# Kernel optimization log

Measured on AMD Instinct MI355X. Metric: run time of the kernel, lower is better.

The kernel has to match this reference:

```python
"""One inference step of a 2-layer hybrid streaming encoder trunk (parallel head groups).

Each layer (sandwich RMSNorm around both sub-layers):
  h   = RMSNorm(x)
  z   = h @ w_in        (single combined projection, columns partitioned among head groups)
  GLA group   (4 heads, dk=64, dv=128): gated linear attention, low-rank forget gate,
              per-head RMSNorm, swish output gate
  RG-LRU group (512 channels, 8 diagonal blocks): width-4 causal depthwise conv, RG-LRU scan,
              gelu gate branch
  x   = x + RMSNorm(concat(gla_out, rglru_out) @ w_out)
  x   = x + RMSNorm(relu(RMSNorm(x) @ w_ff1)^2 @ w_ff2)

Inputs:
  x_prompt    (BATCH, SEQ, D_MODEL)           first frames of new streams (zero state)
  x_sample    (DEC_BATCH, DEC_SEQ, D_MODEL)   next frames of running streams
  state_gla   (DEPTH, DEC_BATCH, GLA_HEADS, GLA_DK, GLA_DV)   GLA matrix state
  state_rglru (DEPTH, DEC_BATCH, RG_WIDTH)                     RG-LRU hidden state
  state_conv  (DEPTH, DEC_BATCH, CONV_W-1, RG_WIDTH)           last 3 conv input rows
  weights (stacked over DEPTH)

Returns the tuple
  (y_prompt     (BATCH, SEQ, D_MODEL),
   y_sample     (DEC_BATCH, DEC_SEQ, D_MODEL),
   gla_prompt   (DEPTH, BATCH, GLA_HEADS, GLA_DK, GLA_DV),
   rglru_prompt (DEPTH, BATCH, RG_WIDTH),
   conv_prompt  (DEPTH, BATCH, CONV_W-1, RG_WIDTH),
   gla_sample   (DEPTH, DEC_BATCH, GLA_HEADS, GLA_DK, GLA_DV),
   rglru_sample (DEPTH, DEC_BATCH, RG_WIDTH),
   conv_sample  (DEPTH, DEC_BATCH, CONV_W-1, RG_WIDTH))
"""
import jax, jax.numpy as jnp
from jax import lax

D_MODEL = 1024
BATCH = 8
SEQ = 2048
DEPTH = 2
DEC_BATCH = 32
DEC_SEQ = 32

CHUNK = 64
GLA_HEADS = 4
GLA_DK = 64
GLA_DV = 128
GLA_QK = GLA_HEADS * GLA_DK
GLA_WIDTH = GLA_HEADS * GLA_DV
GLA_RANK = 16
GLA_TAU = 16.0
RG_WIDTH = D_MODEL - GLA_WIDTH
RG_BLOCKS = 8
RG_BLOCK = RG_WIDTH // RG_BLOCKS
RG_C = 8.0
CONV_W = 4
D_FF = 4 * D_MODEL
EPS = 1e-6
OFF_Q = 0
OFF_K = OFF_Q + GLA_QK
OFF_V = OFF_K + GLA_QK
OFF_G = OFF_V + GLA_WIDTH
OFF_LR = OFF_G + GLA_WIDTH
OFF_XR = OFF_LR + GLA_RANK
OFF_GR = OFF_XR + RG_WIDTH
D_IN = OFF_GR + RG_WIDTH


def rmsnorm(x, g):
    xf = x.astype(jnp.float32)
    y = xf * lax.rsqrt(jnp.mean(xf * xf, axis=-1, keepdims=True) + EPS) * g.astype(jnp.float32)
    return y.astype(x.dtype)


def gla_mix(q, k, v, log_a, S0):
    B, T = q.shape[0], q.shape[1]
    C = min(CHUNK, T)
    n = T // C

    def to_chunks(t):
        return t.reshape(B, n, C, GLA_HEADS, t.shape[-1]).transpose(1, 0, 3, 2, 4)

    causal = jnp.tril(jnp.ones((C, C), dtype=bool))[None, None, :, :, None]

    def step(S, inp):
        qc, kc, vc, lc = inp
        b = jnp.cumsum(lc, axis=2)
        o_inter = jnp.einsum('bhcd,bhde->bhce', qc * jnp.exp(b), S)
        diff = jnp.where(causal, b[:, :, :, None, :] - b[:, :, None, :, :], -jnp.inf)
        att = jnp.einsum('bhid,bhjd,bhijd->bhij', qc, kc, jnp.exp(diff))
        o = o_inter + jnp.einsum('bhij,bhje->bhie', att, vc)
        b_last = b[:, :, -1:, :]
        S_new = jnp.exp(b_last[:, :, 0, :])[..., None] * S + jnp.einsum(
            'bhcd,bhce->bhde', kc * jnp.exp(b_last - b), vc)
        return S_new, o

    S, o = lax.scan(step, S0, (to_chunks(q), to_chunks(k), to_chunks(v), to_chunks(log_a)))
    o = o.transpose(1, 0, 3, 2, 4).reshape(B, T, GLA_HEADS, GLA_DV)
    return o, S


def causal_conv(x, buf, w, b):
    T = x.shape[1]
    xp = jnp.concatenate([buf, x], axis=1)
    y = b + xp[:, 0:T] * w[0]
    for j in range(1, CONV_W):
        y = y + xp[:, j:j + T] * w[j]
    return y, xp[:, -(CONV_W - 1):]


def rg_lru(x, h0, wa, ba, wx, bx, lam):
    B, T = x.shape[0], x.shape[1]
    xb = x.reshape(B, T, RG_BLOCKS, RG_BLOCK)
    r = jax.nn.sigmoid(jnp.einsum('btgi,gij->btgj', xb, wa).reshape(B, T, RG_WIDTH) + ba)
    i = jax.nn.sigmoid(jnp.einsum('btgi,gij->btgj', xb, wx).reshape(B, T, RG_WIDTH) + bx)
    log_a = -RG_C * r * jax.nn.softplus(-lam)
    a = jnp.exp(log_a)
    u = jnp.sqrt(-jnp.expm1(2.0 * log_a)) * (i * x)
    u = u.at[:, 0].add(a[:, 0] * h0)

    def combine(left, right):
        a1, b1 = left
        a2, b2 = right
        return a1 * a2, a2 * b1 + b2

    _, h = lax.associative_scan(combine, (a, u), axis=1)
    return h, h[:, -1]


def layer(x, S0, h0, buf, g_pre_mix, w_in, w_lr2, b_lr, gla_norm, conv_w, conv_b,
          rg_wa, rg_ba, rg_wx, rg_bx, rg_lambda, w_out, g_post_mix, g_pre_ff, w_ff1, w_ff2,
          g_post_ff):
    B, T = x.shape[0], x.shape[1]
    f32 = jnp.float32
    z = rmsnorm(x, g_pre_mix) @ w_in
    q = z[..., OFF_Q:OFF_K].astype(f32).reshape(B, T, GLA_HEADS, GLA_DK) * (GLA_DK ** -0.5)
    k = z[..., OFF_K:OFF_V].astype(f32).reshape(B, T, GLA_HEADS, GLA_DK)
    v = z[..., OFF_V:OFF_G].astype(f32).reshape(B, T, GLA_HEADS, GLA_DV)
    g = z[..., OFF_G:OFF_LR].astype(f32)
    lr = z[..., OFF_LR:OFF_XR].astype(f32)
    xr = z[..., OFF_XR:OFF_GR].astype(f32)
    gr = z[..., OFF_GR:D_IN].astype(f32)

    log_a = (jax.nn.log_sigmoid(lr @ w_lr2.astype(f32) + b_lr.astype(f32)) / GLA_TAU).reshape(
        B, T, GLA_HEADS, GLA_DK)
    o, S = gla_mix(q, k, v, log_a, S0.astype(f32))
    o = o * lax.rsqrt(jnp.mean(o * o, axis=-1, keepdims=True) + EPS) * gla_norm.astype(f32)
    o = o.reshape(B, T, GLA_WIDTH) * jax.nn.silu(g)

    xc, buf_new = causal_conv(xr, buf.astype(f32), conv_w.astype(f32), conv_b.astype(f32))
    hr, h_last = rg_lru(xc, h0.astype(f32), rg_wa.astype(f32), rg_ba.astype(f32),
                        rg_wx.astype(f32), rg_bx.astype(f32), rg_lambda.astype(f32))
    yr = hr * jax.nn.gelu(gr)

    mix = jnp.concatenate([o, yr], axis=-1).astype(x.dtype) @ w_out
    x = x + rmsnorm(mix, g_post_mix)
    f = jnp.square(jax.nn.relu(rmsnorm(x, g_pre_ff) @ w_ff1)) @ w_ff2
    x = x + rmsnorm(f, g_post_ff)
    return x, S, h_last, buf_new


def setup_inputs(seed: int = 0) -> dict:
    key = jax.random.key(seed)
    ks = jax.random.split(key, 32)
    nrm = lambda i, shape, s: jax.random.normal(ks[i], shape, jnp.float32) * s
    a0 = jax.random.uniform(ks[20], (DEPTH, RG_WIDTH), jnp.float32, 0.9, 0.999)
    s0 = a0 ** (1.0 / RG_C)
    rg_lambda = jnp.log(s0) - jnp.log1p(-s0)
    return {
        'x_prompt': nrm(0, (BATCH, SEQ, D_MODEL), 1.0),
        'x_sample': nrm(1, (DEC_BATCH, DEC_SEQ, D_MODEL), 1.0),
        'state_gla': nrm(2, (DEPTH, DEC_BATCH, GLA_HEADS, GLA_DK, GLA_DV), 0.5),
        'state_rglru': nrm(3, (DEPTH, DEC_BATCH, RG_WIDTH), 0.5),
        'state_conv': nrm(4, (DEPTH, DEC_BATCH, CONV_W - 1, RG_WIDTH), 1.0),
        'g_pre_mix': 1.0 + nrm(5, (DEPTH, D_MODEL), 0.02),
        'w_in': nrm(6, (DEPTH, D_MODEL, D_IN), D_MODEL ** -0.5),
        'w_lr2': nrm(7, (DEPTH, GLA_RANK, GLA_QK), GLA_RANK ** -0.5),
        'b_lr': nrm(8, (DEPTH, GLA_QK), 0.1),
        'gla_norm': 1.0 + nrm(9, (DEPTH, GLA_DV), 0.02),
        'conv_w': nrm(10, (DEPTH, CONV_W, RG_WIDTH), CONV_W ** -0.5),
        'conv_b': nrm(11, (DEPTH, RG_WIDTH), 0.02),
        'rg_wa': nrm(12, (DEPTH, RG_BLOCKS, RG_BLOCK, RG_BLOCK), RG_BLOCK ** -0.5),
        'rg_ba': nrm(13, (DEPTH, RG_WIDTH), 0.1),
        'rg_wx': nrm(14, (DEPTH, RG_BLOCKS, RG_BLOCK, RG_BLOCK), RG_BLOCK ** -0.5),
        'rg_bx': nrm(15, (DEPTH, RG_WIDTH), 0.1),
        'rg_lambda': rg_lambda,
        'w_out': nrm(16, (DEPTH, D_MODEL, D_MODEL), D_MODEL ** -0.5),
        'g_post_mix': 1.0 + nrm(17, (DEPTH, D_MODEL), 0.02),
        'g_pre_ff': 1.0 + nrm(18, (DEPTH, D_MODEL), 0.02),
        'w_ff1': nrm(19, (DEPTH, D_MODEL, D_FF), D_MODEL ** -0.5),
        'w_ff2': nrm(21, (DEPTH, D_FF, D_MODEL), D_FF ** -0.5),
        'g_post_ff': 1.0 + nrm(22, (DEPTH, D_MODEL), 0.02),
    }


def reference(x_prompt, x_sample, state_gla, state_rglru, state_conv, g_pre_mix, w_in, w_lr2,
              b_lr, gla_norm, conv_w, conv_b, rg_wa, rg_ba, rg_wx, rg_bx, rg_lambda, w_out,
              g_post_mix, g_pre_ff, w_ff1, w_ff2, g_post_ff):
    f32 = jnp.float32
    xp = x_prompt
    xs = x_sample
    gla_p, rg_p, cv_p, gla_s, rg_s, cv_s = [], [], [], [], [], []
    for l in range(DEPTH):
        params = (g_pre_mix[l], w_in[l], w_lr2[l], b_lr[l], gla_norm[l], conv_w[l], conv_b[l],
                  rg_wa[l], rg_ba[l], rg_wx[l], rg_bx[l], rg_lambda[l], w_out[l], g_post_mix[l],
                  g_pre_ff[l], w_ff1[l], w_ff2[l], g_post_ff[l])
        xp, S, h, buf = layer(xp,
                              jnp.zeros((BATCH, GLA_HEADS, GLA_DK, GLA_DV), f32),
                              jnp.zeros((BATCH, RG_WIDTH), f32),
                              jnp.zeros((BATCH, CONV_W - 1, RG_WIDTH), f32),
                              *params)
        gla_p.append(S)
        rg_p.append(h)
        cv_p.append(buf)
        xs, S2, h2, buf2 = layer(xs, state_gla[l], state_rglru[l], state_conv[l], *params)
        gla_s.append(S2)
        rg_s.append(h2)
        cv_s.append(buf2)
    gla_prompt = jnp.stack(gla_p)
    rglru_prompt = jnp.stack(rg_p)
    conv_prompt = jnp.stack(cv_p)
    gla_sample = jnp.stack(gla_s)
    rglru_sample = jnp.stack(rg_s)
    conv_sample = jnp.stack(cv_s)
    return (xp, xs, gla_prompt, rglru_prompt, conv_prompt, gla_sample, rglru_sample, conv_sample)
```

## Files before the change

kernel.hip:

```cpp
#include <hip/hip_runtime.h>
#include <hip/hip_cooperative_groups.h>
#include <cstdio>
#include <cstdint>
namespace cg = cooperative_groups;
__device__ __forceinline__ int opaque_tid() { int t = threadIdx.x; asm volatile("" : "+v"(t)); return t; }
namespace pg8 {
#define PG8_LAS __attribute__((address_space(3)))
typedef unsigned short bf16_t;
typedef short bf16x8 __attribute__((ext_vector_type(8)));
typedef float f32x4 __attribute__((ext_vector_type(4)));
typedef unsigned u32x4 __attribute__((ext_vector_type(4)));
constexpr int BM = 256, BK = 64, HALF = 128, HTB = HALF * BK * 2  , STAGE_BYTES = 8 * HTB, NXCD = 8, WGM = 8;

__host__ __device__ __forceinline__ int lds_byte(int r, int c) { const int st = (r >> 4) * 2 + (c >> 5), rr = r & 15, cc = c & 31, ob = rr * 64 + cc * 2; return st * 1024 + (ob ^ (((ob >> 9) & 1) << 5)); }
__host__ __device__ __forceinline__ void stage_rc(int b, int& R, int& C) { const int st = b / 1024, sb = b % 1024, swz = sb ^ (((sb >> 9) & 1) << 5); R = (st >> 1) * 16 + swz / 64; C = (st & 1) * 32 + (swz % 64) / 2; }
__host__ __device__ __forceinline__ int perm32(int rho) { const int n = rho >> 4, i = rho & 15; return 8 * (i >> 2) + 4 * n + (i & 3); }

struct Unit { int pm, pn; };
struct Gemm { const bf16_t* A; const bf16_t* Bt; int M, N, K; };

struct StaticOrder {
    int nM, nN, nwg, G, c;
    __host__ __device__ void init(int M, int N, int G_, int c_) { nM = M / BM; nN = N / BM; nwg = nM * nN; G = G_; c = c_; }
    __host__ __device__ bool next(int i, Unit& u) const {
        const long L = (long)i * G + c; if (L >= nwg) return false;
        int wgid = (int)L; { const int q = nwg / NXCD, r = nwg % NXCD, xcd = wgid % NXCD, off = wgid / NXCD; wgid = (xcd < r ? xcd * (q + 1) : r * (q + 1) + (xcd - r) * q) + off; }
        const int nig = WGM * nN, gid = wgid / nig, fm = gid * WGM, gsz = (nM - fm) < WGM ? (nM - fm) : WGM;
        u.pm = fm + ((wgid % nig) % gsz); u.pn = (wgid % nig) / gsz; return true;
    }
    __device__ __forceinline__ void a_ready(const Unit&) const {}
    __device__ __forceinline__ void done(const Unit&) const {}
};

__device__ __forceinline__ unsigned cvt_pk_bf16(float lo, float hi) { unsigned r; asm volatile("v_cvt_pk_bf16_f32 %0, %1, %2" : "=v"(r) : "v"(lo), "v"(hi)); return r; }
template <int ACT> struct EpiBf16 {
    static constexpr bool PERM = true, AFTER_DRAIN = false;
    bf16_t* O; int ldc;
    __device__ __forceinline__ void operator()(const f32x4 (&acc)[2][2][4][2], const Unit& u, int wr, int wc, int fr, int fq) const {
        const int row0 = u.pm * BM + wr * 64 + fr; const int col0 = u.pn * BM + wc * 32 + 8 * fq;
#pragma unroll
        for (int ai = 0; ai < 2; ++ai)
#pragma unroll
            for (int m = 0; m < 4; ++m) { bf16_t* rowp = O + (size_t)(row0 + ai * HALF + m * 16) * ldc + col0;
#pragma unroll
                for (int bj = 0; bj < 2; ++bj) { f32x4 v0 = acc[ai][bj][m][0], v1 = acc[ai][bj][m][1];
                    if (ACT == 2) {
#pragma unroll
                        for (int e = 0; e < 4; ++e) { float a = fmaxf(v0[e], 0.f), b = fmaxf(v1[e], 0.f); v0[e] = a * a; v1[e] = b * b; }
                    }
                    u32x4 w; w.x = cvt_pk_bf16(v0[0], v0[1]); w.y = cvt_pk_bf16(v0[2], v0[3]); w.z = cvt_pk_bf16(v1[0], v1[1]); w.w = cvt_pk_bf16(v1[2], v1[3]);
                    *(u32x4*)(rowp + bj * HALF) = w; } }
    }
};

template <class Epi, class Sched, bool ALIGN_EPI = false, bool SP2 = false>
__device__ __forceinline__ void gemm_phase(PG8_LAS unsigned char* lds, const Gemm g, const Sched& S, const Epi& E) {
    const int tid = opaque_tid(), wid = __builtin_amdgcn_readfirstlane(tid >> 6), lane = tid & 63, wr = wid >> 2, wc = wid & 3, fr = lane & 15, fq = lane >> 4;
    const int K = g.K, nt = K / BK;
    unsigned voffA[2], voffB[2];
#pragma unroll
    for (int i = 0; i < 2; ++i) { int R, C; stage_rc(tid * 16 + i * 8192, R, C); const int Rb = Epi::PERM ? ((R & ~31) + perm32(R & 31)) : R;
        voffA[i] = (unsigned)(R * K + C) * 2u; voffB[i] = (unsigned)(Rb * K + C) * 2u; }
    const size_t kstep = (size_t)(BK * 2);
    const size_t hstep = (size_t)HALF * K * 2;
    const size_t tstep = 2 * hstep;
    const unsigned ldsw = (unsigned)wid * 1024u;
    const int aoff = lds_byte(wr * 64 + fr, fq * 8), boff = lds_byte(wc * 32 + fr, fq * 8);
#define PG8_SA(b, h) (((b) * 2 + (h)) * HTB)
#define PG8_SB(b, h) ((4 + (b) * 2 + (h)) * HTB)
#define PG8_STAGE(bufoff, gbase, voff) do { _Pragma("unroll") for (int _i = 0; _i < 2; ++_i) \
        __builtin_amdgcn_global_load_lds((const unsigned*)((const char*)(gbase) + (voff)[_i]), (PG8_LAS unsigned*)(lds + (bufoff) + ldsw + _i * 8192), 16, 0, 0); } while (0)
#define PG8_LDA(dst, b, h) do { _Pragma("unroll") for (int m = 0; m < 4; ++m) _Pragma("unroll") for (int k = 0; k < 2; ++k) dst[m][k] = *(const PG8_LAS bf16x8*)(lds + PG8_SA(b, h) + aoff + m * 2048 + k * 1024); } while (0)
#define PG8_LDB(dst, b, h) do { _Pragma("unroll") for (int n = 0; n < 2; ++n) _Pragma("unroll") for (int k = 0; k < 2; ++k) dst[n][k] = *(const PG8_LAS bf16x8*)(lds + PG8_SB(b, h) + boff + n * 2048 + k * 1024); } while (0)
#define PG8_MMA(ai, bj, At, Bt) do { __builtin_amdgcn_s_setprio(1); _Pragma("unroll") for (int m = 0; m < 4; ++m) _Pragma("unroll") for (int n = 0; n < 2; ++n) _Pragma("unroll") for (int k = 0; k < 2; ++k) \
        acc[ai][bj][m][n] = __builtin_amdgcn_mfma_f32_16x16x32_bf16(Bt[n][k], At[m][k], acc[ai][bj][m][n], 0, 0, 0); __builtin_amdgcn_s_setprio(0); } while (0)
#define PG8_WAIT_V(n) asm volatile("s_waitcnt vmcnt(" #n ")" ::: "memory")
#define PG8_WAIT_L(n) asm volatile("s_waitcnt lgkmcnt(" #n ")" ::: "memory")
#define PG8_BAR __builtin_amdgcn_s_barrier()
#define PG8_SCHED __builtin_amdgcn_sched_barrier(0)
    Unit cur, nxt; int ui = 0;
    if (!S.next(0, cur)) return;
    f32x4 acc[2][2][4][2];
#pragma unroll
    for (int a = 0; a < 2; ++a)
#pragma unroll
        for (int b = 0; b < 2; ++b)
#pragma unroll
            for (int m = 0; m < 4; ++m)
#pragma unroll
                for (int n = 0; n < 2; ++n) acc[a][b][m][n] = (f32x4){0.f, 0.f, 0.f, 0.f};
    bf16x8 At[4][2], B0[2][2], B1[2][2];
    const char* cA = (const char*)g.A + (size_t)cur.pm * tstep; const char* cB = (const char*)g.Bt + (size_t)cur.pn * tstep;
    S.a_ready(cur);
    if constexpr (SP2) {
        PG8_STAGE(PG8_SB(0, 0), cB, voffB); PG8_STAGE(PG8_SB(0, 1), cB + hstep, voffB); PG8_STAGE(PG8_SA(0, 0), cA, voffA); PG8_STAGE(PG8_SA(0, 1), cA + hstep, voffA);
        if (wr == 1) PG8_BAR;
        PG8_WAIT_V(2); PG8_BAR;
        PG8_STAGE(PG8_SB(1, 0), cB + kstep, voffB); PG8_STAGE(PG8_SA(1, 0), cA + kstep, voffA); PG8_STAGE(PG8_SB(1, 1), cB + hstep + kstep, voffB);
        PG8_WAIT_V(6); PG8_BAR;
    } else {
        PG8_STAGE(PG8_SB(0, 0), cB, voffB); PG8_STAGE(PG8_SA(0, 0), cA, voffA); PG8_STAGE(PG8_SB(0, 1), cB + hstep, voffB); PG8_STAGE(PG8_SA(0, 1), cA + hstep, voffA);
        if (wr == 1) PG8_BAR;
        PG8_WAIT_V(4); PG8_BAR;
        PG8_STAGE(PG8_SB(1, 0), cB + kstep, voffB); PG8_STAGE(PG8_SA(1, 0), cA + kstep, voffA); PG8_STAGE(PG8_SB(1, 1), cB + hstep + kstep, voffB);
        PG8_WAIT_V(6); PG8_BAR;
    }
    for (;;) {
        const bool has_next = S.next(ui + 1, nxt);
        const char* nA = has_next ? (const char*)g.A + (size_t)nxt.pm * tstep : cA; const char* nB = has_next ? (const char*)g.Bt + (size_t)nxt.pn * tstep : cB;
        for (int t = 0; t < nt; t += 2) {
            const bool last = (t == nt - 2);
            const char* a1 = cA + (size_t)(t + 1) * kstep;
            const char* a2 = last ? nA : cA + (size_t)(t + 2) * kstep; const char* b2 = last ? nB : cB + (size_t)(t + 2) * kstep;
            const char* a3 = a2 + kstep; const char* b3 = b2 + kstep;
            if (last && has_next) S.a_ready(nxt);
            if constexpr (SP2) {
            PG8_LDB(B0, 0, 0); PG8_LDB(B1, 0, 1); PG8_SCHED; PG8_LDA(At, 0, 0); PG8_STAGE(PG8_SA(1, 1), a1 + hstep, voffA);
            PG8_WAIT_V(8); PG8_WAIT_L(0); PG8_BAR; PG8_MMA(0, 0, At, B0); PG8_MMA(0, 1, At, B1); PG8_BAR; PG8_SCHED;
            PG8_LDA(At, 0, 1); PG8_STAGE(PG8_SB(0, 0), b2, voffB); PG8_STAGE(PG8_SB(0, 1), b2 + hstep, voffB); PG8_STAGE(PG8_SA(0, 0), a2, voffA);
            PG8_WAIT_V(8); PG8_WAIT_L(0); PG8_BAR; PG8_MMA(1, 0, At, B0); PG8_MMA(1, 1, At, B1); PG8_BAR; PG8_SCHED;
            PG8_LDB(B0, 1, 0); PG8_LDB(B1, 1, 1); PG8_SCHED; PG8_LDA(At, 1, 0); PG8_STAGE(PG8_SA(0, 1), a2 + hstep, voffA);
            PG8_WAIT_V(8); PG8_WAIT_L(0); PG8_BAR; PG8_MMA(0, 0, At, B0); PG8_MMA(0, 1, At, B1); PG8_BAR; PG8_SCHED;
            PG8_LDA(At, 1, 1); PG8_STAGE(PG8_SB(1, 0), b3, voffB); PG8_STAGE(PG8_SB(1, 1), b3 + hstep, voffB); PG8_STAGE(PG8_SA(1, 0), a3, voffA);
            PG8_WAIT_V(8); PG8_WAIT_L(0); PG8_BAR; PG8_MMA(1, 0, At, B0); PG8_MMA(1, 1, At, B1); PG8_BAR; PG8_SCHED;
            } else {
            PG8_LDB(B0, 0, 0); PG8_SCHED; PG8_LDA(At, 0, 0); PG8_STAGE(PG8_SA(1, 1), a1 + hstep, voffA);
            PG8_WAIT_L(8); PG8_BAR; PG8_WAIT_L(0); PG8_MMA(0, 0, At, B0); PG8_BAR; PG8_SCHED;
            PG8_LDB(B1, 0, 1); PG8_STAGE(PG8_SB(0, 0), b2, voffB);
            PG8_BAR; PG8_WAIT_L(0); PG8_MMA(0, 1, At, B1); PG8_BAR;
            PG8_LDA(At, 0, 1); PG8_STAGE(PG8_SA(0, 0), a2, voffA);
            PG8_BAR; PG8_WAIT_L(0); PG8_MMA(1, 0, At, B0); PG8_BAR; PG8_SCHED;
            PG8_STAGE(PG8_SB(0, 1), b2 + hstep, voffB);
            PG8_WAIT_V(6); PG8_BAR; PG8_MMA(1, 1, At, B1); PG8_BAR;
            PG8_LDB(B0, 1, 0); PG8_SCHED; PG8_LDA(At, 1, 0); PG8_STAGE(PG8_SA(0, 1), a2 + hstep, voffA);
            PG8_WAIT_L(8); PG8_BAR; PG8_WAIT_L(0); PG8_MMA(0, 0, At, B0); PG8_BAR; PG8_SCHED;
            PG8_LDB(B1, 1, 1); PG8_STAGE(PG8_SB(1, 0), b3, voffB);
            PG8_BAR; PG8_WAIT_L(0); PG8_MMA(0, 1, At, B1); PG8_BAR;
            PG8_LDA(At, 1, 1); PG8_STAGE(PG8_SA(1, 0), a3, voffA);
            PG8_BAR; PG8_WAIT_L(0); PG8_MMA(1, 0, At, B0); PG8_BAR; PG8_SCHED;
            PG8_STAGE(PG8_SB(1, 1), b3 + hstep, voffB);
            PG8_WAIT_V(6); PG8_BAR; PG8_MMA(1, 1, At, B1); PG8_BAR;
            }
        }
        if constexpr (ALIGN_EPI) { if (wr == 0) PG8_BAR; }
        if constexpr (!Epi::AFTER_DRAIN) { E(acc, cur, wr, wc, fr, fq); S.done(cur); }
        if (!has_next) break;
#pragma unroll
        for (int a = 0; a < 2; ++a)
#pragma unroll
            for (int b = 0; b < 2; ++b)
#pragma unroll
                for (int m = 0; m < 4; ++m)
#pragma unroll
                    for (int n = 0; n < 2; ++n) acc[a][b][m][n] = (f32x4){0.f, 0.f, 0.f, 0.f};
        cur = nxt; cA = nA; cB = nB; ++ui;
        if constexpr (ALIGN_EPI) { if (wr == 1) PG8_BAR; }
    }
    PG8_WAIT_V(0);
    if constexpr (!ALIGN_EPI) { if (wr == 0) PG8_BAR; }
    PG8_BAR;
    if constexpr (Epi::AFTER_DRAIN) { E.fused(acc, cur, wr, wc, fr, fq, lds, wid, lane); S.done(cur); }
#undef PG8_SA
#undef PG8_SB
#undef PG8_STAGE
#undef PG8_LDA
#undef PG8_LDB
#undef PG8_MMA
#undef PG8_WAIT_V
#undef PG8_WAIT_L
#undef PG8_BAR
#undef PG8_SCHED
}
}

#define LAS __attribute__((address_space(3)))
typedef unsigned short bf16;
typedef float f32x4 __attribute__((ext_vector_type(4)));
typedef float f32x2 __attribute__((ext_vector_type(2)));
typedef short bf16x8 __attribute__((ext_vector_type(8)));
typedef unsigned u32x4 __attribute__((ext_vector_type(4)));
typedef unsigned u32x2 __attribute__((ext_vector_type(2)));

constexpr int NWAVES = 8, NTHR = 512;
constexpr int DM = 1024, MP = 16384, MS = 1024, M = MP + MS, DIN = 2576, NZ = 2560, FF = 4096;
constexpr float EPS = 1e-6f;
constexpr size_t MiB = 1u << 20;
constexpr size_t W_IN = 0, W_OUT = W_IN + (size_t)NZ * DM * 2, W_FF1 = W_OUT + (size_t)DM * DM * 2, W_FF2 = W_FF1 + (size_t)FF * DM * 2,
                 W_LR = W_FF2 + (size_t)FF * DM * 2, W_RG = W_LR + 16 * DM * 2, LAYER_W = W_RG + 8 * 128 * 64 * 2;
constexpr size_t WS_W = 1 * MiB, WS_H = 49 * MiB, WS_GO = 83 * MiB, WS_BIG = 117 * MiB, WS_Z = WS_BIG, WS_MIX = WS_BIG + 85 * MiB, WS_DS = WS_BIG + 119 * MiB, WS_DEC = WS_BIG + 135 * MiB, WS_LR = 253 * MiB, WS_CA = 254 * MiB + 256 * 1024, WS_END = 256 * MiB;
static_assert(WS_W + 2 * LAYER_W <= WS_H, "weights fit");
static_assert((size_t)M * DM * 2 == 34 * MiB && (size_t)M * NZ * 2 == 85 * MiB && (size_t)M * FF * 2 == 136 * MiB, "sizes");
constexpr size_t OUT_GLA_P = 17825792, OUT_RG_P = 18350080, OUT_CV_P = 18358272, OUT_GLA_S = 18382848, OUT_RG_S = 20480000, OUT_CV_S = 20512768, OUT_TOTAL = 20611072;
constexpr int LDS_BYTES = 147456;

struct Args { const float* in[23]; float* out; unsigned char* ws; };
enum { I_XP = 0, I_XS, I_SGLA, I_SRG, I_SCV, I_GPRE, I_WIN, I_WLR2, I_BLR, I_GNORM, I_CW, I_CB, I_WA, I_BA, I_WX, I_BX, I_LAM, I_WOUT, I_GPOST, I_GPREFF, I_WFF1, I_WFF2, I_GPOSTFF };

#define LDS_BAR() do { asm volatile("s_waitcnt lgkmcnt(0)" ::: "memory"); __builtin_amdgcn_s_barrier(); asm volatile("" ::: "memory"); } while (0)
#define LDS_WAIT() asm volatile("s_waitcnt lgkmcnt(0)" ::: "memory")

__device__ __forceinline__ unsigned pk2(float lo, float hi) { return pg8::cvt_pk_bf16(lo, hi); }
__device__ __forceinline__ unsigned short f2bf(float f) { return (unsigned short)(pk2(f, 0.f) & 0xffffu); }
__device__ __forceinline__ float bf2f(unsigned short u) { return __uint_as_float(((unsigned)u) << 16); }
__device__ __forceinline__ float blo(unsigned w) { return __uint_as_float(w << 16); }
__device__ __forceinline__ float bhi(unsigned w) { return __uint_as_float(w & 0xffff0000u); }
__device__ __forceinline__ void unpack8(u32x4 v, float (&f)[8]) { f[0] = blo(v.x); f[1] = bhi(v.x); f[2] = blo(v.y); f[3] = bhi(v.y); f[4] = blo(v.z); f[5] = bhi(v.z); f[6] = blo(v.w); f[7] = bhi(v.w); }
__device__ __forceinline__ u32x4 pack8(const float (&f)[8]) { u32x4 o; o.x = pk2(f[0], f[1]); o.y = pk2(f[2], f[3]); o.z = pk2(f[4], f[5]); o.w = pk2(f[6], f[7]); return o; }
__device__ __forceinline__ float wave_sum(float v) {
#pragma unroll
    for (int o = 1; o < 64; o <<= 1) v += __shfl_xor(v, o);
    return v;
}
__device__ __forceinline__ float sigm(float x) { return __builtin_amdgcn_rcpf(1.f + __expf(-x)); }
__device__ __forceinline__ float gelu_tanh(float x) { const float u = 0.7978845608028654f * (x + 0.044715f * x * x * x); const float e = __expf(-2.f * fabsf(u)); float th = (1.f - e) * __builtin_amdgcn_rcpf(1.f + e); th = u < 0.f ? -th : th; return 0.5f * x * (1.f + th); }
__device__ __forceinline__ const float* xrow_in(const Args& A, int m) { return m < MP ? A.in[I_XP] + (size_t)m * DM : A.in[I_XS] + (size_t)(m - MP) * DM; }

__device__ __forceinline__ void p0_transpose_item(const float* W, int ldw, int col0, int K, bf16* WT, int row_off, LAS float* scr, int kb, int nb, int lane) {
    const int k0 = 64 * kb, n0 = 32 * nb;
#pragma unroll 8
    for (int i = 0; i < 32; ++i) { const int kk = 2 * i + (lane >> 5); scr[kk * 33 + (lane & 31)] = W[(size_t)(k0 + kk) * ldw + col0 + n0 + (lane & 31)]; }
    LDS_WAIT(); asm volatile("" ::: "memory");
    const int c = lane & 7;
#pragma unroll
    for (int j = 0; j < 4; ++j) { const int n = (lane >> 3) + 8 * j; const LAS float* s = scr + (8 * c) * 33 + n;
        u32x4 o; o.x = pk2(s[0 * 33], s[1 * 33]); o.y = pk2(s[2 * 33], s[3 * 33]); o.z = pk2(s[4 * 33], s[5 * 33]); o.w = pk2(s[6 * 33], s[7 * 33]);
        *(u32x4*)(WT + (size_t)(row_off + n0 + n) * K + k0 + 8 * c) = o; }
    LDS_WAIT(); asm volatile("" ::: "memory");
}

template <bool HAS_GO, bool HAS_H>
__device__ __forceinline__ void row_op(const float* xs, const bf16* go, const f32x4 (&ga)[4], float* xo, const f32x4 (&gb)[4], bf16* hb, int lane) {
    f32x4 x[4];
#pragma unroll
    for (int j = 0; j < 4; ++j) x[j] = *(const f32x4*)(xs + 4 * lane + 256 * j);
    if (HAS_GO) {
        f32x4 f[4]; float ss = 0.f;
#pragma unroll
        for (int j = 0; j < 4; ++j) { const u32x2 wv = *(const u32x2*)(go + 4 * lane + 256 * j); f[j] = (f32x4){blo(wv.x), bhi(wv.x), blo(wv.y), bhi(wv.y)};
            ss += (f[j].x * f[j].x + f[j].y * f[j].y) + (f[j].z * f[j].z + f[j].w * f[j].w); }
        const float rstd = rsqrtf(wave_sum(ss) * (1.f / DM) + EPS);
#pragma unroll
        for (int j = 0; j < 4; ++j) { x[j] = x[j] + f[j] * rstd * ga[j]; *(f32x4*)(xo + 4 * lane + 256 * j) = x[j]; }
    }
    if (HAS_H) {
        float s2 = 0.f;
#pragma unroll
        for (int j = 0; j < 4; ++j) s2 += (x[j].x * x[j].x + x[j].y * x[j].y) + (x[j].z * x[j].z + x[j].w * x[j].w);
        const float r2 = rsqrtf(wave_sum(s2) * (1.f / DM) + EPS);
#pragma unroll
        for (int j = 0; j < 4; ++j) { const f32x4 hv = x[j] * r2 * gb[j]; u32x2 o; o.x = pk2(hv.x, hv.y); o.y = pk2(hv.z, hv.w); *(u32x2*)(hb + 4 * lane + 256 * j) = o; }
    }
}
__device__ __forceinline__ void load_g(const float* g, int lane, f32x4 (&v)[4]) {
#pragma unroll
    for (int j = 0; j < 4; ++j) v[j] = *(const f32x4*)(g + 4 * lane + 256 * j);
}

template <int MODE>
__device__ __forceinline__ void gla_item(LAS unsigned char* L, const Args& A, int l, int b, int h, int c) {
    const int tid = opaque_tid(), w = __builtin_amdgcn_readfirstlane(tid >> 6), lane = tid & 63, r = lane & 15, q = lane >> 4;
    const int t = tid >> 3, oct = tid & 7, o8 = oct * 8, tsw = t ^ (oct << 3);
    LAS bf16* QT = (LAS bf16*)(L + 0); LAS bf16* KT = (LAS bf16*)(L + 9216); LAS bf16* KHT = (LAS bf16*)(L + 18432); LAS bf16* ATT = (LAS bf16*)(L + 27648);
    LAS bf16* VT = (LAS bf16*)(L + 36864); LAS bf16* ST = (LAS bf16*)(L + 55296); LAS bf16* GS = (LAS bf16*)(L + 73728);
    LAS float* LRS = (LAS float*)(L + 91136); LAS float* WL = (LAS float*)(L + 95232); LAS float* SEG = (LAS float*)(L + 99328);
    LAS float* SSQ = (LAS float*)(L + 101376); LAS float* BL = (LAS float*)(L + 101888);
    constexpr bool SMP = (MODE == 0), DO_OUT = (MODE != 1), DO_S = (MODE != 2);
    const int ntok = SMP ? 32 : 64, row0 = SMP ? MP + b * 32 : b * 2048 + c * 64;
    const int item = (b * 4 + h) * 32 + c;
    const bf16* Z = (const bf16*)(A.ws + WS_Z); bf16* MIX = (bf16*)(A.ws + WS_MIX); const float* LR = (const float*)(A.ws + WS_LR);
    bf16* DS = (bf16*)(A.ws + WS_DS) + (size_t)item * 8192; float* DEC = (float*)(A.ws + WS_DEC) + (size_t)item * 64;
    const bool valid = t < ntok;
    const u32x4 z4 = (u32x4){0u, 0u, 0u, 0u};
    const bf16* zr = Z + (size_t)(row0 + t) * NZ;
    u32x4 rq = z4, rk, rv0, rv1, rg0 = z4, rg1 = z4; f32x2 rl;
    rk = valid ? *(const u32x4*)(zr + 256 + h * 64 + o8) : z4;
    rv0 = valid ? *(const u32x4*)(zr + 512 + h * 128 + o8) : z4; rv1 = valid ? *(const u32x4*)(zr + 512 + h * 128 + 64 + o8) : z4;
    rl = valid ? *(const f32x2*)(LR + (size_t)(row0 + t) * 16 + oct * 2) : (f32x2){0.f, 0.f};
    if (DO_OUT) { rq = valid ? *(const u32x4*)(zr + h * 64 + o8) : z4; rg0 = valid ? *(const u32x4*)(zr + 1024 + h * 128 + o8) : z4; rg1 = valid ? *(const u32x4*)(zr + 1024 + h * 128 + 64 + o8) : z4; }
    f32x4 S[4];
#pragma unroll
    for (int n = 0; n < 4; ++n) S[n] = (f32x4){0.f, 0.f, 0.f, 0.f};
    if (MODE == 0) { const float* s0 = A.in[I_SGLA] + ((size_t)(l * 32 + b) * 4 + h) * 8192;
#pragma unroll
        for (int n = 0; n < 4; ++n) S[n] = *(const f32x4*)(s0 + (16 * n + r) * 128 + 16 * w + q * 4);
#pragma unroll
        for (int n = 0; n < 4; ++n)
#pragma unroll
            for (int i = 0; i < 4; ++i) ST[(16 * w + q * 4 + i) * 72 + 16 * n + r] = f2bf(S[n][i]);
    }
    if (MODE == 2) {
#pragma unroll
        for (int k = 0; k < 2; ++k) { const int idx = tid + 512 * k, row = idx >> 3, c8 = (idx & 7) * 8; *(LAS u32x4*)(ST + row * 72 + c8) = *(const u32x4*)(DS + row * 64 + c8); }
    }
    { const int idx = tid * 2, j = idx >> 6, d = idx & 63; const float* src = A.in[I_WLR2] + (size_t)(l * 16 + j) * 256 + h * 64 + d; WL[j * 64 + d] = src[0]; WL[j * 64 + d + 1] = src[1]; }
    float blr[8];
#pragma unroll
    for (int dd = 0; dd < 8; ++dd) blr[dd] = A.in[I_BLR][l * 256 + h * 64 + o8 + dd];
    const int mi = w >> 1;
    LRS[t * 16 + oct * 2] = rl.x; LRS[t * 16 + oct * 2 + 1] = rl.y;
    LDS_BAR();
    float la[8];
    {
        float lrv[16];
#pragma unroll
        for (int j4 = 0; j4 < 4; ++j4) { const f32x4 v = *(const LAS f32x4*)(LRS + t * 16 + j4 * 4); lrv[j4 * 4] = v.x; lrv[j4 * 4 + 1] = v.y; lrv[j4 * 4 + 2] = v.z; lrv[j4 * 4 + 3] = v.w; }
#pragma unroll
        for (int dd = 0; dd < 8; ++dd) la[dd] = blr[dd];
#pragma unroll
        for (int j = 0; j < 16; ++j) { const f32x4 w0 = *(const LAS f32x4*)(WL + j * 64 + o8), w1 = *(const LAS f32x4*)(WL + j * 64 + o8 + 4);
            la[0] += lrv[j] * w0.x; la[1] += lrv[j] * w0.y; la[2] += lrv[j] * w0.z; la[3] += lrv[j] * w0.w;
            la[4] += lrv[j] * w1.x; la[5] += lrv[j] * w1.y; la[6] += lrv[j] * w1.z; la[7] += lrv[j] * w1.w; }
#pragma unroll
        for (int dd = 0; dd < 8; ++dd) { const float x = la[dd]; const float ls = fminf(x, 0.f) - __logf(1.f + __expf(-fabsf(x))); la[dd] = valid ? ls * (1.f / 16.f) : 0.f; }
#pragma unroll
        for (int dd = 0; dd < 8; ++dd) { float v = la[dd]; float u = __shfl_up(v, 8); if (lane >= 8) v += u; u = __shfl_up(v, 16); if (lane >= 16) v += u; u = __shfl_up(v, 32); if (lane >= 32) v += u; la[dd] = v; }
        if ((lane >> 3) == 7) { *(LAS f32x4*)(SEG + w * 64 + o8) = (f32x4){la[0], la[1], la[2], la[3]}; *(LAS f32x4*)(SEG + w * 64 + o8 + 4) = (f32x4){la[4], la[5], la[6], la[7]}; }
    }
    LDS_BAR();
    float bl[8];
    {
        float pre[8];
// ... 171 lines not shown
    const int nm = ntok >> 4;
    for (int m = 0; m < nm; ++m) {
        unsigned short grv[4][4];
        if (MODE == 2) {
#pragma unroll
            for (int n = 0; n < 4; ++n)
#pragma unroll
                for (int i = 0; i < 4; ++i) grv[n][i] = Z[(size_t)(row0 + 16 * m + 4 * q + i) * NZ + 2048 + ch0 + 16 * n + r];
        }
        f32x4 acc[8];
#pragma unroll
        for (int k = 0; k < 8; ++k) acc[k] = (f32x4){0.f, 0.f, 0.f, 0.f};
#pragma unroll
        for (int ks = 0; ks < 2; ++ks) { const bf16x8 a = *(const LAS bf16x8*)(XCB + (16 * m + r) * 72 + ks * 32 + q * 8);
#pragma unroll
            for (int k = 0; k < 8; ++k) acc[k] = __builtin_amdgcn_mfma_f32_16x16x32_bf16(a, Bf[k][ks], acc[k], 0, 0, 0); }
#pragma unroll
        for (int n = 0; n < 4; ++n) {
            float av[4], uv[4]; float Aq = 1.f, Uq = 0.f;
#pragma unroll
            for (int i = 0; i < 4; ++i) { const float rr = sigm(acc[n][i] + ba_[n]), ii = sigm(acc[4 + n][i] + bx_[n]);
                const float a = __expf(-rr * sp_[n]); const float xcv = bf2f(XCB[(16 * m + 4 * q + i) * 72 + 16 * n + r]);
                const float u = __builtin_amdgcn_sqrtf(fmaxf(1.f - a * a, 0.f)) * ii * xcv;
                av[i] = a; uv[i] = u; Uq = a * Uq + u; Aq = a * Aq; }
            { const float A1 = __shfl_up(Aq, 16), U1 = __shfl_up(Uq, 16); if (q >= 1) { Uq = Aq * U1 + Uq; Aq = Aq * A1; } }
            { const float A2 = __shfl_up(Aq, 32), U2 = __shfl_up(Uq, 32); if (q >= 2) { Uq = Aq * U2 + Uq; Aq = Aq * A2; } }
            const float Am = __shfl(Aq, 48 + r), Um = __shfl(Uq, 48 + r);
            if (MODE == 1) { Ut[n] = Am * Ut[n] + Um; At[n] = Am * At[n]; }
            else {
                const float Aex = __shfl_up(Aq, 16), Uex = __shfl_up(Uq, 16);
                float hin = (q == 0) ? hc[n] : Aex * hc[n] + Uex;
#pragma unroll
                for (int i = 0; i < 4; ++i) { hin = av[i] * hin + uv[i]; XR[(16 * m + 4 * q + i) * 64 + 16 * n + r] = f2bf(hin * gelu_tanh(bf2f(grv[n][i]))); }
                hc[n] = Am * hc[n] + Um;
            }
        }
    }
    if (MODE == 1) { if (q == 0) {
#pragma unroll
        for (int n = 0; n < 4; ++n) { const int ix = (b * 32 + c) * 512 + ch0 + 16 * n + r; CA[ix] = At[n]; CU[ix] = Ut[n]; } } }
    else {
        LDS_WAIT(); asm volatile("" ::: "memory");
#pragma unroll
        for (int s = 0; s < 8; ++s) { const int t = s * 8 + tl; if (t < ntok) *(u32x4*)(MIX + (size_t)(row0 + t) * DM + 512 + ch0 + oct * 8) = *(const LAS u32x4*)(XR + t * 64 + oct * 8); }
        if ((smp || c == 31) && q == 0) {
#pragma unroll
            for (int n = 0; n < 4; ++n) A.out[(smp ? OUT_RG_S : OUT_RG_P) + (size_t)(l * nbt + b) * 512 + ch0 + 16 * n + r] = hc[n]; }
    }
    LDS_BAR();
}

__global__ void __launch_bounds__(NTHR) fwd_megakernel(Args A) {
    extern __shared__ __attribute__((aligned(16))) unsigned char lds_raw[];
    cg::grid_group grid = cg::this_grid();
    LAS unsigned char* L = (LAS unsigned char*)lds_raw;
    const int G = gridDim.x, blk = blockIdx.x, NGW = G * NWAVES;
#define PHASE_IDS() const int tid = opaque_tid(), lane = tid & 63, wave = __builtin_amdgcn_readfirstlane(tid >> 6), gw = blk * NWAVES + wave; (void)tid; (void)lane; (void)gw
    unsigned char* ws = A.ws;
    bf16* H = (bf16*)(ws + WS_H); bf16* GO = (bf16*)(ws + WS_GO); bf16* Zb = (bf16*)(ws + WS_Z); bf16* MIX = (bf16*)(ws + WS_MIX); bf16* HMID = (bf16*)(ws + WS_BIG);
    float* LR = (float*)(ws + WS_LR);

    {
        PHASE_IDS();
        LAS float* scr = (LAS float*)(L + wave * 16384);
        for (int it = gw; it < 2 * 5888; it += NGW) {
            const int l = it / 5888; int r = it % 5888; bf16* wl = (bf16*)(ws + WS_W + (size_t)l * LAYER_W);
            const float* win = A.in[I_WIN] + (size_t)l * DM * DIN;
            if (r < 768) { p0_transpose_item(win, DIN, 0, DM, wl + W_IN / 2, 0, scr, r / 48, r % 48, lane); }
            else if (r < 1280) { r -= 768; p0_transpose_item(win, DIN, 1552, DM, wl + W_IN / 2, 1536, scr, r / 32, r % 32, lane); }
            else if (r < 1792) { r -= 1280; p0_transpose_item(A.in[I_WOUT] + (size_t)l * DM * DM, DM, 0, DM, wl + W_OUT / 2, 0, scr, r / 32, r % 32, lane); }
            else if (r < 3840) { r -= 1792; p0_transpose_item(A.in[I_WFF1] + (size_t)l * DM * FF, FF, 0, DM, wl + W_FF1 / 2, 0, scr, r / 128, r % 128, lane); }
            else { r -= 3840; p0_transpose_item(A.in[I_WFF2] + (size_t)l * FF * DM, DM, 0, FF, wl + W_FF2 / 2, 0, scr, r / 32, r % 32, lane); }
        }
        const int gt = blk * NTHR + tid, NGT = G * NTHR;
        for (int idx = gt; idx < 2 * 16 * 1024; idx += NGT) { const int l = idx >> 14, j = (idx >> 10) & 15, k = idx & 1023;
            ((bf16*)(ws + WS_W + (size_t)l * LAYER_W + W_LR))[j * 1024 + k] = f2bf(A.in[I_WIN][(size_t)l * DM * DIN + (size_t)k * DIN + 1536 + j]); }
        for (int idx = gt; idx < 2 * 8 * 128 * 64; idx += NGT) { const int l = idx >> 16, g = (idx >> 13) & 7, n = (idx >> 6) & 127, k = idx & 63;
            const float v = n < 64 ? A.in[I_WA][((size_t)(l * 8 + g) * 64 + k) * 64 + n] : A.in[I_WX][((size_t)(l * 8 + g) * 64 + k) * 64 + n - 64];
            ((bf16*)(ws + WS_W + (size_t)l * LAYER_W + W_RG))[(g * 128 + n) * 64 + k] = f2bf(v); }
        f32x4 gz[4], gb[4];
#pragma unroll
        for (int j = 0; j < 4; ++j) gz[j] = (f32x4){0.f, 0.f, 0.f, 0.f};
        load_g(A.in[I_GPRE], lane, gb);
        for (int m = gw; m < M; m += NGW) row_op<false, true>(xrow_in(A, m), nullptr, gz, nullptr, gb, H + (size_t)m * DM, lane);
    }
    grid.sync();

#pragma unroll
    for (int l = 0; l < 2; ++l) {
        const bf16* wl = (const bf16*)(ws + WS_W + (size_t)l * LAYER_W);
        {
            pg8::Gemm g{H, wl + W_IN / 2, M, NZ, DM}; pg8::StaticOrder S; S.init(M, NZ, G, blk);
            pg8::EpiBf16<0> E{Zb, NZ};
            pg8::gemm_phase<pg8::EpiBf16<0>, pg8::StaticOrder, true, true>(L, g, S, E);
            PHASE_IDS();
            const int r = lane & 15, q = lane >> 4; const bf16* wlr = wl + W_LR / 2;
            for (int grp = gw; grp < M / 16; grp += NGW) {
                f32x4 acc = (f32x4){0.f, 0.f, 0.f, 0.f};
                const bf16* ap = H + (size_t)(grp * 16 + r) * DM + q * 8; const bf16* bp = wlr + r * DM + q * 8;
#pragma unroll 4
                for (int k0 = 0; k0 < DM; k0 += 32) { const bf16x8 av = *(const bf16x8*)(ap + k0), bv = *(const bf16x8*)(bp + k0); acc = __builtin_amdgcn_mfma_f32_16x16x32_bf16(av, bv, acc, 0, 0, 0); }
#pragma unroll
                for (int i = 0; i < 4; ++i) LR[(size_t)(grp * 16 + q * 4 + i) * 16 + r] = acc[i];
            }
        }
        grid.sync();
        for (int it = blk; it < 1408; it += G) {
            if (it < 256) rg_item<1>(L, A, l, 0, it >> 5, it & 31);
            else if (it < 1280) { const int j = it - 256; gla_item<1>(L, A, l, j >> 7, (j >> 5) & 3, j & 31); }
            else { const int j = it - 1280; gla_item<0>(L, A, l, j >> 2, j & 3, 0); }
        }
        grid.sync();
        { PHASE_IDS(); gla_scan(A, l, blk * NTHR + tid, G * NTHR); }
        for (int it = blk; it < 288; it += G) { const int smp = it >= 256 ? 1 : 0; rg_item<2>(L, A, l, smp, smp ? it - 256 : it >> 5, smp ? 0 : it & 31); }
        grid.sync();
        for (int it = blk; it < 1024; it += G) gla_item<2>(L, A, l, it >> 7, (it >> 5) & 3, it & 31);
        grid.sync();
        {
            pg8::Gemm g{MIX, wl + W_OUT / 2, M, DM, DM}; pg8::StaticOrder S; S.init(M, DM, G, blk);
            pg8::EpiBf16<0> E{GO, DM};
            pg8::gemm_phase<pg8::EpiBf16<0>, pg8::StaticOrder, true, true>(L, g, S, E);
        }
        grid.sync();
        {
            PHASE_IDS();
            f32x4 ga[4], gb[4]; load_g(A.in[I_GPOST] + l * DM, lane, ga); load_g(A.in[I_GPREFF] + l * DM, lane, gb);
            for (int m = gw; m < M; m += NGW) { const float* xs = (l == 0) ? xrow_in(A, m) : A.out + (size_t)m * DM;
                row_op<true, true>(xs, GO + (size_t)m * DM, ga, A.out + (size_t)m * DM, gb, H + (size_t)m * DM, lane); }
        }
        grid.sync();
        {
            pg8::Gemm g{H, wl + W_FF1 / 2, M, FF, DM}; pg8::StaticOrder S; S.init(M, FF, G, blk);
            pg8::EpiBf16<2> E{HMID, FF};
            pg8::gemm_phase<pg8::EpiBf16<2>, pg8::StaticOrder, true, true>(L, g, S, E);
        }
        grid.sync();
        {
            pg8::Gemm g{HMID, wl + W_FF2 / 2, M, DM, FF}; pg8::StaticOrder S; S.init(M, DM, G, blk);
            pg8::EpiBf16<0> E{GO, DM};
            pg8::gemm_phase<pg8::EpiBf16<0>, pg8::StaticOrder, true, true>(L, g, S, E);
        }
        grid.sync();
        {
            PHASE_IDS();
            f32x4 ga[4], gb[4]; load_g(A.in[I_GPOSTFF] + l * DM, lane, ga); load_g(A.in[I_GPRE] + DM, lane, gb);
            if (l == 0) { for (int m = gw; m < M; m += NGW) row_op<true, true>(A.out + (size_t)m * DM, GO + (size_t)m * DM, ga, A.out + (size_t)m * DM, gb, H + (size_t)m * DM, lane); grid.sync(); }
            else { for (int m = gw; m < M; m += NGW) row_op<true, false>(A.out + (size_t)m * DM, GO + (size_t)m * DM, ga, A.out + (size_t)m * DM, gb, nullptr, lane); }
        }
    }
}

extern "C" void kernel_launch(void* const* d_in, const int* in_sizes, int n_in, void* d_out, int out_size, void* d_ws, size_t ws_size, hipStream_t stream) {
    static int grid_blocks = 0;
    if (grid_blocks == 0) {
        if (n_in != 23 || (size_t)out_size != OUT_TOTAL || ws_size < WS_END) { fprintf(stderr, "kernel_launch: unexpected shapes n_in=%d out=%d ws=%zu\n", n_in, out_size, ws_size); grid_blocks = -1; return; }
        int dev = 0, cus = 0, per_cu = 0;
        hipGetDevice(&dev);
        hipDeviceGetAttribute(&cus, hipDeviceAttributeMultiprocessorCount, dev);
        hipFuncSetAttribute((const void*)fwd_megakernel, hipFuncAttributeMaxDynamicSharedMemorySize, LDS_BYTES);
        hipOccupancyMaxActiveBlocksPerMultiprocessor(&per_cu, (const void*)fwd_megakernel, NTHR, LDS_BYTES);
        if (per_cu < 1) { fprintf(stderr, "kernel_launch: occupancy query says %d blocks/CU\n", per_cu); per_cu = 1; }
        (void)hipGetLastError();
        grid_blocks = cus * per_cu;
    }
    if (grid_blocks < 0) return;
    Args a{};
    for (int i = 0; i < 23; ++i) a.in[i] = (const float*)d_in[i];
    a.out = (float*)d_out; a.ws = (unsigned char*)d_ws;
    void* args[] = {&a};
    hipError_t e = hipLaunchCooperativeKernel((const void*)fwd_megakernel, dim3(grid_blocks), dim3(NTHR), args, LDS_BYTES, stream);
    if (e != hipSuccess) fprintf(stderr, "cooperative launch failed: %s (grid %d)\n", hipGetErrorString(e), grid_blocks);
}
```

Before: 1.890 ms.

## Split-K the decode-row tiles of the out and FF2 GEMMs

Adds a SplitOrder schedule that keeps the 256 regular tiles of the prompt rows. The 16 tiles covering the last 1024 (decode) rows are split eight ways along K, and each split writes fp32 partials to workspace. The following row_op sums the eight partials before the RMSNorm/residual. This aims to fill otherwise idle workgroups in the tail wave of the out-proj and FF2 GEMMs. The cost is extra fp32 partial traffic and a buffer repurposing (layer-0 next-input written into MIX, which then feeds the next w_in GEMM), and both rely on hardcoded sizes.

```diff
diff --git a/kernel.hip b/kernel.hip
--- a/kernel.hip
+++ b/kernel.hip
@@ -16,28 +16,44 @@
 __host__ __device__ __forceinline__ void stage_rc(int b, int& R, int& C) { const int st = b / 1024, sb = b % 1024, swz = sb ^ (((sb >> 9) & 1) << 5); R = (st >> 1) * 16 + swz / 64; C = (st & 1) * 32 + (swz % 64) / 2; }
 __host__ __device__ __forceinline__ int perm32(int rho) { const int n = rho >> 4, i = rho & 15; return 8 * (i >> 2) + 4 * n + (i & 3); }
 
-struct Unit { int pm, pn; };
+struct Unit { int pm, pn, k0, nt, ks; };
 struct Gemm { const bf16_t* A; const bf16_t* Bt; int M, N, K; };
 
 struct StaticOrder {
-    int nM, nN, nwg, G, c;
-    __host__ __device__ void init(int M, int N, int G_, int c_) { nM = M / BM; nN = N / BM; nwg = nM * nN; G = G_; c = c_; }
-    __host__ __device__ bool next(int i, Unit& u) const {
-        const long L = (long)i * G + c; if (L >= nwg) return false;
-        int wgid = (int)L; { const int q = nwg / NXCD, r = nwg % NXCD, xcd = wgid % NXCD, off = wgid / NXCD; wgid = (xcd < r ? xcd * (q + 1) : r * (q + 1) + (xcd - r) * q) + off; }
+    int nM, nN, nwg, G, c, ntf;
+    __host__ __device__ void init(int M, int N, int K, int G_, int c_) { nM = M / BM; nN = N / BM; nwg = nM * nN; G = G_; c = c_; ntf = K / BK; }
+    __host__ __device__ void map(int wgid, Unit& u) const { { const int q = nwg / NXCD, r = nwg % NXCD, xcd = wgid % NXCD, off = wgid / NXCD; wgid = (xcd < r ? xcd * (q + 1) : r * (q + 1) + (xcd - r) * q) + off; }
         const int nig = WGM * nN, gid = wgid / nig, fm = gid * WGM, gsz = (nM - fm) < WGM ? (nM - fm) : WGM;
-        u.pm = fm + ((wgid % nig) % gsz); u.pn = (wgid % nig) / gsz; return true;
-    }
+        u.pm = fm + ((wgid % nig) % gsz); u.pn = (wgid % nig) / gsz; u.k0 = 0; u.nt = ntf; u.ks = -1; }
+    __host__ __device__ bool next(int i, Unit& u) const { const long L = (long)i * G + c; if (L >= nwg) return false; map((int)L, u); return true; }
     __device__ __forceinline__ void a_ready(const Unit&) const {}
     __device__ __forceinline__ void done(const Unit&) const {}
 };
+struct SplitOrder {
+    StaticOrder P; int nsplit, ntsub;
+    __host__ __device__ void init(int K, int G_, int c_, int nsplit_) { P.init(16384, 1024, K, G_, c_); nsplit = nsplit_; ntsub = K / BK / nsplit_; }
+    __host__ __device__ bool next(int i, Unit& u) const { const long L = (long)i * P.G + P.c; if (L < 256) { P.map((int)L, u); return true; }
+        const int s = (int)(L - 256); if (s >= 16 * nsplit) return false; const int su = s / nsplit, ks = s % nsplit; u.pm = 64 + (su >> 2); u.pn = su & 3; u.k0 = ks * ntsub * BK; u.nt = ntsub; u.ks = ks; return true; }
+    __device__ __forceinline__ void a_ready(const Unit&) const {}
+    __device__ __forceinline__ void done(const Unit&) const {}
+};
+
 
 __device__ __forceinline__ unsigned cvt_pk_bf16(float lo, float hi) { unsigned r; asm volatile("v_cvt_pk_bf16_f32 %0, %1, %2" : "=v"(r) : "v"(lo), "v"(hi)); return r; }
 template <int ACT> struct EpiBf16 {
     static constexpr bool PERM = true, AFTER_DRAIN = false;
-    bf16_t* O; int ldc;
+    bf16_t* O; int ldc; float* part;
     __device__ __forceinline__ void operator()(const f32x4 (&acc)[2][2][4][2], const Unit& u, int wr, int wc, int fr, int fq) const {
         const int row0 = u.pm * BM + wr * 64 + fr; const int col0 = u.pn * BM + wc * 32 + 8 * fq;
+        if (u.ks >= 0) {
+#pragma unroll
+            for (int ai = 0; ai < 2; ++ai)
+#pragma unroll
+                for (int m = 0; m < 4; ++m) { float* rowp = part + ((size_t)u.ks << 20) + (size_t)(row0 - 16384 + ai * HALF + m * 16) * 1024 + col0;
+#pragma unroll
+                    for (int bj = 0; bj < 2; ++bj) { *(f32x4*)(rowp + bj * HALF) = acc[ai][bj][m][0]; *(f32x4*)(rowp + bj * HALF + 4) = acc[ai][bj][m][1]; } }
+            return;
+        }
 #pragma unroll
         for (int ai = 0; ai < 2; ++ai)
 #pragma unroll
@@ -56,7 +72,7 @@
 template <class Epi, class Sched, bool ALIGN_EPI = false, bool SP2 = false>
 __device__ __forceinline__ void gemm_phase(PG8_LAS unsigned char* lds, const Gemm g, const Sched& S, const Epi& E) {
     const int tid = opaque_tid(), wid = __builtin_amdgcn_readfirstlane(tid >> 6), lane = tid & 63, wr = wid >> 2, wc = wid & 3, fr = lane & 15, fq = lane >> 4;
-    const int K = g.K, nt = K / BK;
+    const int K = g.K;
     unsigned voffA[2], voffB[2];
 #pragma unroll
     for (int i = 0; i < 2; ++i) { int R, C; stage_rc(tid * 16 + i * 8192, R, C); const int Rb = Epi::PERM ? ((R & ~31) + perm32(R & 31)) : R;
@@ -90,7 +106,7 @@
 #pragma unroll
                 for (int n = 0; n < 2; ++n) acc[a][b][m][n] = (f32x4){0.f, 0.f, 0.f, 0.f};
     bf16x8 At[4][2], B0[2][2], B1[2][2];
-    const char* cA = (const char*)g.A + (size_t)cur.pm * tstep; const char* cB = (const char*)g.Bt + (size_t)cur.pn * tstep;
+    const char* cA = (const char*)g.A + (size_t)cur.pm * tstep + (size_t)cur.k0 * 2; const char* cB = (const char*)g.Bt + (size_t)cur.pn * tstep + (size_t)cur.k0 * 2;
     S.a_ready(cur);
     if constexpr (SP2) {
         PG8_STAGE(PG8_SB(0, 0), cB, voffB); PG8_STAGE(PG8_SB(0, 1), cB + hstep, voffB); PG8_STAGE(PG8_SA(0, 0), cA, voffA); PG8_STAGE(PG8_SA(0, 1), cA + hstep, voffA);
@@ -107,7 +123,8 @@
     }
     for (;;) {
         const bool has_next = S.next(ui + 1, nxt);
-        const char* nA = has_next ? (const char*)g.A + (size_t)nxt.pm * tstep : cA; const char* nB = has_next ? (const char*)g.Bt + (size_t)nxt.pn * tstep : cB;
+        const char* nA = has_next ? (const char*)g.A + (size_t)nxt.pm * tstep + (size_t)nxt.k0 * 2 : cA; const char* nB = has_next ? (const char*)g.Bt + (size_t)nxt.pn * tstep + (size_t)nxt.k0 * 2 : cB;
+        const int nt = cur.nt;
         for (int t = 0; t < nt; t += 2) {
             const bool last = (t == nt - 2);
             const char* a1 = cA + (size_t)(t + 1) * kstep;
@@ -229,14 +246,18 @@
 }
 
 template <bool HAS_GO, bool HAS_H>
-__device__ __forceinline__ void row_op(const float* xs, const bf16* go, const f32x4 (&ga)[4], float* xo, const f32x4 (&gb)[4], bf16* hb, int lane) {
+__device__ __forceinline__ void row_op(const float* xs, const bf16* go, const float* part, const f32x4 (&ga)[4], float* xo, const f32x4 (&gb)[4], bf16* hb, int lane) {
     f32x4 x[4];
 #pragma unroll
     for (int j = 0; j < 4; ++j) x[j] = *(const f32x4*)(xs + 4 * lane + 256 * j);
     if (HAS_GO) {
         f32x4 f[4]; float ss = 0.f;
 #pragma unroll
-        for (int j = 0; j < 4; ++j) { const u32x2 wv = *(const u32x2*)(go + 4 * lane + 256 * j); f[j] = (f32x4){blo(wv.x), bhi(wv.x), blo(wv.y), bhi(wv.y)};
+        for (int j = 0; j < 4; ++j) {
+            if (part) { f[j] = *(const f32x4*)(part + 4 * lane + 256 * j);
+#pragma unroll
+                for (int ks = 1; ks < 8; ++ks) f[j] = f[j] + *(const f32x4*)(part + ((size_t)ks << 20) + 4 * lane + 256 * j); }
+            else { const u32x2 wv = *(const u32x2*)(go + 4 * lane + 256 * j); f[j] = (f32x4){blo(wv.x), bhi(wv.x), blo(wv.y), bhi(wv.y)}; }
             ss += (f[j].x * f[j].x + f[j].y * f[j].y) + (f[j].z * f[j].z + f[j].w * f[j].w); }
         const float rstd = rsqrtf(wave_sum(ss) * (1.f / DM) + EPS);
 #pragma unroll
@@ -574,7 +595,7 @@
 #pragma unroll
         for (int j = 0; j < 4; ++j) gz[j] = (f32x4){0.f, 0.f, 0.f, 0.f};
         load_g(A.in[I_GPRE], lane, gb);
-        for (int m = gw; m < M; m += NGW) row_op<false, true>(xrow_in(A, m), nullptr, gz, nullptr, gb, H + (size_t)m * DM, lane);
+        for (int m = gw; m < M; m += NGW) row_op<false, true>(xrow_in(A, m), nullptr, nullptr, gz, nullptr, gb, H + (size_t)m * DM, lane);
     }
     grid.sync();
 
@@ -582,14 +603,15 @@
     for (int l = 0; l < 2; ++l) {
         const bf16* wl = (const bf16*)(ws + WS_W + (size_t)l * LAYER_W);
         {
-            pg8::Gemm g{H, wl + W_IN / 2, M, NZ, DM}; pg8::StaticOrder S; S.init(M, NZ, G, blk);
-            pg8::EpiBf16<0> E{Zb, NZ};
+            const bf16* Hin = (l == 0) ? H : MIX;
+            pg8::Gemm g{Hin, wl + W_IN / 2, M, NZ, DM}; pg8::StaticOrder S; S.init(M, NZ, DM, G, blk);
+            pg8::EpiBf16<0> E{Zb, NZ, nullptr};
             pg8::gemm_phase<pg8::EpiBf16<0>, pg8::StaticOrder, true, true>(L, g, S, E);
             PHASE_IDS();
             const int r = lane & 15, q = lane >> 4; const bf16* wlr = wl + W_LR / 2;
             for (int grp = gw; grp < M / 16; grp += NGW) {
                 f32x4 acc = (f32x4){0.f, 0.f, 0.f, 0.f};
-                const bf16* ap = H + (size_t)(grp * 16 + r) * DM + q * 8; const bf16* bp = wlr + r * DM + q * 8;
+                const bf16* ap = Hin + (size_t)(grp * 16 + r) * DM + q * 8; const bf16* bp = wlr + r * DM + q * 8;
 #pragma unroll 4
                 for (int k0 = 0; k0 < DM; k0 += 32) { const bf16x8 av = *(const bf16x8*)(ap + k0), bv = *(const bf16x8*)(bp + k0); acc = __builtin_amdgcn_mfma_f32_16x16x32_bf16(av, bv, acc, 0, 0, 0); }
 #pragma unroll
@@ -609,35 +631,35 @@
         for (int it = blk; it < 1024; it += G) gla_item<2>(L, A, l, it >> 7, (it >> 5) & 3, it & 31);
         grid.sync();
         {
-            pg8::Gemm g{MIX, wl + W_OUT / 2, M, DM, DM}; pg8::StaticOrder S; S.init(M, DM, G, blk);
-            pg8::EpiBf16<0> E{GO, DM};
-            pg8::gemm_phase<pg8::EpiBf16<0>, pg8::StaticOrder, true, true>(L, g, S, E);
+            pg8::Gemm g{MIX, wl + W_OUT / 2, M, DM, DM}; pg8::SplitOrder S; S.init(DM, G, blk, 8);
+            pg8::EpiBf16<0> E{GO, DM, (float*)(ws + WS_Z)};
+            pg8::gemm_phase<pg8::EpiBf16<0>, pg8::SplitOrder, true, true>(L, g, S, E);
         }
         grid.sync();
         {
             PHASE_IDS();
             f32x4 ga[4], gb[4]; load_g(A.in[I_GPOST] + l * DM, lane, ga); load_g(A.in[I_GPREFF] + l * DM, lane, gb);
             for (int m = gw; m < M; m += NGW) { const float* xs = (l == 0) ? xrow_in(A, m) : A.out + (size_t)m * DM;
-                row_op<true, true>(xs, GO + (size_t)m * DM, ga, A.out + (size_t)m * DM, gb, H + (size_t)m * DM, lane); }
+                row_op<true, true>(xs, GO + (size_t)m * DM, m >= MP ? (const float*)(ws + WS_Z) + (size_t)(m - MP) * DM : nullptr, ga, A.out + (size_t)m * DM, gb, H + (size_t)m * DM, lane); }
         }
         grid.sync();
         {
-            pg8::Gemm g{H, wl + W_FF1 / 2, M, FF, DM}; pg8::StaticOrder S; S.init(M, FF, G, blk);
-            pg8::EpiBf16<2> E{HMID, FF};
+            pg8::Gemm g{H, wl + W_FF1 / 2, M, FF, DM}; pg8::StaticOrder S; S.init(M, FF, DM, G, blk);
+            pg8::EpiBf16<2> E{HMID, FF, nullptr};
             pg8::gemm_phase<pg8::EpiBf16<2>, pg8::StaticOrder, true, true>(L, g, S, E);
         }
         grid.sync();
         {
-            pg8::Gemm g{HMID, wl + W_FF2 / 2, M, DM, FF}; pg8::StaticOrder S; S.init(M, DM, G, blk);
-            pg8::EpiBf16<0> E{GO, DM};
-            pg8::gemm_phase<pg8::EpiBf16<0>, pg8::StaticOrder, true, true>(L, g, S, E);
+            pg8::Gemm g{HMID, wl + W_FF2 / 2, M, DM, FF}; pg8::SplitOrder S; S.init(FF, G, blk, 8);
+            pg8::EpiBf16<0> E{GO, DM, (float*)(ws + WS_H)};
+            pg8::gemm_phase<pg8::EpiBf16<0>, pg8::SplitOrder, true, true>(L, g, S, E);
         }
         grid.sync();
         {
             PHASE_IDS();
             f32x4 ga[4], gb[4]; load_g(A.in[I_GPOSTFF] + l * DM, lane, ga); load_g(A.in[I_GPRE] + DM, lane, gb);
-            if (l == 0) { for (int m = gw; m < M; m += NGW) row_op<true, true>(A.out + (size_t)m * DM, GO + (size_t)m * DM, ga, A.out + (size_t)m * DM, gb, H + (size_t)m * DM, lane); grid.sync(); }
-            else { for (int m = gw; m < M; m += NGW) row_op<true, false>(A.out + (size_t)m * DM, GO + (size_t)m * DM, ga, A.out + (size_t)m * DM, gb, nullptr, lane); }
+            if (l == 0) { for (int m = gw; m < M; m += NGW) row_op<true, true>(A.out + (size_t)m * DM, GO + (size_t)m * DM, m >= MP ? (const float*)(ws + WS_H) + (size_t)(m - MP) * DM : nullptr, ga, A.out + (size_t)m * DM, gb, MIX + (size_t)m * DM, lane); grid.sync(); }
+            else { for (int m = gw; m < M; m += NGW) row_op<true, false>(A.out + (size_t)m * DM, GO + (size_t)m * DM, m >= MP ? (const float*)(ws + WS_H) + (size_t)(m - MP) * DM : nullptr, ga, A.out + (size_t)m * DM, gb, nullptr, lane); }
         }
     }
 }
```

New measurement: 1.863 ms. Within noise of the previous version (-1.4%).
